# Performance work log

Hardware: AMD Instinct MI355X
Metric: run time of the kernel (lower is better)

The kernel has to match this reference:

```python
"""Hybrid chunk-causal streaming encoder trunk: DEPTH interleaved residual layers.

Layer i uses token mixer (i mod 2): 0 = Mamba-2 SSD mixer, 1 = differential attention.
Every layer is followed by a gated ConvFFN channel mixer. All sub-layers are pre-RMSNorm residual.

Inputs:
  x         (BATCH, SEQ, D_MODEL) float32  residual stream
  positions (BATCH, SEQ) int32             absolute frame positions (stream offset + index)
  plus per-layer parameters (see setup_inputs)
Output:
  (BATCH, SEQ, D_MODEL) float32
"""
import math
import jax, jax.numpy as jnp
from jax import lax

D_MODEL = 1024
BATCH = 8
SEQ = 2048
DEPTH = 4

CHUNK = 64
N_MIXERS = 2
N_SSD_LAYERS = (DEPTH + 1) // 2
N_ATTN_LAYERS = DEPTH // 2
EPS = 1e-6

SSD_EXPAND = 2
SSD_D_INNER = SSD_EXPAND * D_MODEL
SSD_HEAD_DIM = 64
SSD_HEADS = SSD_D_INNER // SSD_HEAD_DIM
SSD_GROUPS = 4
SSD_HEADS_PER_GROUP = SSD_HEADS // SSD_GROUPS
SSD_STATE = 128
SSD_CONV = 4
SSD_CONV_CH = SSD_D_INNER + 2 * SSD_GROUPS * SSD_STATE
SSD_IN = SSD_D_INNER + SSD_CONV_CH + SSD_HEADS

ATTN_HEADS = 8
ATTN_HEAD_DIM = D_MODEL // ATTN_HEADS // 2
ATTN_V_DIM = 2 * ATTN_HEAD_DIM
ATTN_IN = 3 * D_MODEL
ROPE_THETA = 500000.0
ROPE_DIM = ATTN_HEAD_DIM // 4
Q_BLOCK = 128

D_FF = 2816
FFN_CONV = 3


def rmsnorm(x, g):
    xf = x.astype(jnp.float32)
    y = xf * lax.rsqrt(jnp.mean(xf * xf, axis=-1, keepdims=True) + EPS)
    return (y * g).astype(x.dtype)


def causal_dwconv(x, w, b):
    k_width = w.shape[0]
    s = x.shape[1]
    xp = jnp.pad(x, ((0, 0), (k_width - 1, 0), (0, 0)))
    y = b
    for k in range(k_width):
        y = y + w[k] * xp[:, k:k + s]
    return y


def rope_tables(positions):
    inv_freq = ROPE_THETA ** (-jnp.arange(0, ROPE_DIM, 2, dtype=jnp.float32) / ROPE_DIM)
    ang = positions.astype(jnp.float32)[..., None] * inv_freq
    return jnp.cos(ang), jnp.sin(ang)


def apply_partial_rope(t, cos, sin):
    half = ROPE_DIM // 2
    c = cos[:, :, None, None, :]
    s = sin[:, :, None, None, :]
    tf = t.astype(jnp.float32)
    x1, x2, rest = tf[..., :half], tf[..., half:ROPE_DIM], tf[..., ROPE_DIM:]
    out = jnp.concatenate([x1 * c - x2 * s, x2 * c + x1 * s, rest], axis=-1)
    return out.astype(t.dtype)


def ssd_mixer(xn, in_w, conv_w, conv_b, dt_bias, a_log, d_skip, norm_g, out_w):
    b, s, _ = xn.shape
    nc = s // CHUNK
    G, R, P, N = SSD_GROUPS, SSD_HEADS_PER_GROUP, SSD_HEAD_DIM, SSD_STATE
    proj = xn @ in_w
    z = proj[..., :SSD_D_INNER]
    xbc = proj[..., SSD_D_INNER:SSD_D_INNER + SSD_CONV_CH]
    dt = proj[..., SSD_D_INNER + SSD_CONV_CH:]
    xbc = jax.nn.silu(causal_dwconv(xbc, conv_w, conv_b))
    xs = xbc[..., :SSD_D_INNER].reshape(b, nc, CHUNK, G, R, P)
    Bm = xbc[..., SSD_D_INNER:SSD_D_INNER + G * N].reshape(b, nc, CHUNK, G, N)
    Cm = xbc[..., SSD_D_INNER + G * N:].reshape(b, nc, CHUNK, G, N)
    dt = jax.nn.softplus(dt + dt_bias).reshape(b, nc, CHUNK, G, R)
    a = -jnp.exp(a_log).reshape(G, R)
    dA = (dt * a).transpose(0, 3, 4, 1, 2)
    x_dt = xs * dt[..., None]
    a_cs = jnp.cumsum(dA, axis=-1)
    seg = a_cs[..., :, None] - a_cs[..., None, :]
    tril = jnp.tril(jnp.ones((CHUNK, CHUNK), dtype=bool))
    lmat = jnp.where(tril, jnp.exp(jnp.where(tril, seg, -jnp.inf)), 0.0)
    cb = jnp.einsum("bclgn,bcsgn->bgcls", Cm, Bm)
    y_diag = jnp.einsum("bgrcls,bcsgrp->bclgrp", cb[:, :, None] * lmat, x_dt)
    decay = jnp.exp(a_cs[..., -1:] - a_cs)
    states = jnp.einsum("bclgn,bgrcl,bclgrp->cbgrpn", Bm, decay, x_dt)
    chunk_decay = jnp.exp(a_cs[..., -1]).transpose(3, 0, 1, 2)

    def step(h, inp):
        st, dec = inp
        return dec[..., None, None] * h + st, h

    _, h_in = lax.scan(step, jnp.zeros_like(states[0]), (states, chunk_decay))
    y_off = jnp.einsum("bclgn,cbgrpn,bgrcl->bclgrp", Cm, h_in, jnp.exp(a_cs))
    y = y_diag + y_off + xs * d_skip.reshape(G, R)[:, :, None]
    y = y.reshape(b, s, SSD_D_INNER)
    yg = (y * jax.nn.silu(z)).reshape(b, s, G, SSD_D_INNER // G)
    yg = rmsnorm(yg, 1.0).reshape(b, s, SSD_D_INNER) * norm_g
    return yg.astype(xn.dtype) @ out_w


def diff_attention(xn, cos, sin, in_w, q_norm_g, k_norm_g, lq1, lk1, lq2, lk2,
                   subln_g, out_w, lambda_init):
    b, s, _ = xn.shape
    H, HD = ATTN_HEADS, ATTN_HEAD_DIM
    proj = xn @ in_w
    q = proj[..., :D_MODEL].reshape(b, s, H, 2, HD)
    k = proj[..., D_MODEL:2 * D_MODEL].reshape(b, s, H, 2, HD)
    v = proj[..., 2 * D_MODEL:].reshape(b, s, H, ATTN_V_DIM)
    q = apply_partial_rope(rmsnorm(q, q_norm_g), cos, sin)
    k = apply_partial_rope(rmsnorm(k, k_norm_g), cos, sin)
    lam = (jnp.exp(jnp.sum(lq1.astype(jnp.float32) * lk1.astype(jnp.float32)))
           - jnp.exp(jnp.sum(lq2.astype(jnp.float32) * lk2.astype(jnp.float32)))
           + lambda_init)
    scale = 1.0 / math.sqrt(HD)
    outs = []
    for blk in range(s // Q_BLOCK):
        q0, q1 = blk * Q_BLOCK, (blk + 1) * Q_BLOCK
        qb = q[:, q0:q1]
        kc = k[:, :q1]
        vc = v[:, :q1]
        sc = jnp.einsum("bqhcd,bkhcd->bhcqk", qb, kc).astype(jnp.float32) * scale
        q_chunk = (q0 + jnp.arange(Q_BLOCK)) // CHUNK
        k_chunk = jnp.arange(q1) // CHUNK
        allowed = k_chunk[None, :] <= q_chunk[:, None]
        sc = jnp.where(allowed, sc, -jnp.inf)
        p = jax.nn.softmax(sc, axis=-1)
        attn = p[:, :, 0] - lam * p[:, :, 1]
        outs.append(jnp.einsum("bhqk,bkhe->bqhe", attn.astype(v.dtype), vc))
    o = jnp.concatenate(outs, axis=1)
    o = rmsnorm(o, subln_g) * (1.0 - lambda_init)
    return o.reshape(b, s, H * ATTN_V_DIM).astype(xn.dtype) @ out_w


def conv_ffn(xn, up_w, conv_w, conv_b, down_w):
    h = causal_dwconv(xn @ up_w, conv_w, conv_b)
    g, u = h[..., :D_FF], h[..., D_FF:]
    return (jax.nn.silu(g) * u) @ down_w


def setup_inputs(seed: int = 0) -> dict:
    key = jax.random.key(seed)
    ks = jax.random.split(key, 32)
    f32 = jnp.float32

    def nrm(k, shape, std):
        return jax.random.normal(k, shape, f32) * std

    def gain(k, shape):
        return 1.0 + 0.05 * jax.random.normal(k, shape, f32)

    out_scale = 1.0 / math.sqrt(2 * DEPTH)
    x = jax.random.normal(ks[0], (BATCH, SEQ, D_MODEL), f32)
    start = jax.random.randint(ks[1], (BATCH,), 0, 64) * CHUNK
    positions = (start[:, None] + jnp.arange(SEQ)[None, :]).astype(jnp.int32)
    dt0 = jnp.exp(jax.random.uniform(ks[6], (N_SSD_LAYERS, SSD_HEADS), f32,
                                     math.log(0.001), math.log(0.1)))
    return {
        "x": x,
        "positions": positions,
        "norm_mix_g": gain(ks[2], (DEPTH, D_MODEL)),
        "norm_ffn_g": gain(ks[3], (DEPTH, D_MODEL)),
        "ssd_in_w": nrm(ks[4], (N_SSD_LAYERS, D_MODEL, SSD_IN), D_MODEL ** -0.5),
        "ssd_conv_w": nrm(ks[5], (N_SSD_LAYERS, SSD_CONV, SSD_CONV_CH), SSD_CONV ** -0.5),
        "ssd_conv_b": nrm(ks[7], (N_SSD_LAYERS, SSD_CONV_CH), 0.02),
        "ssd_dt_bias": dt0 + jnp.log(-jnp.expm1(-dt0)),
        "ssd_a_log": jnp.log(jax.random.uniform(ks[8], (N_SSD_LAYERS, SSD_HEADS), f32, 1.0, 16.0)),
        "ssd_d": gain(ks[9], (N_SSD_LAYERS, SSD_HEADS)),
        "ssd_norm_g": gain(ks[10], (N_SSD_LAYERS, SSD_D_INNER)),
        "ssd_out_w": nrm(ks[11], (N_SSD_LAYERS, SSD_D_INNER, D_MODEL), SSD_D_INNER ** -0.5 * out_scale),
        "attn_in_w": nrm(ks[12], (N_ATTN_LAYERS, D_MODEL, ATTN_IN), D_MODEL ** -0.5),
        "attn_q_norm_g": gain(ks[13], (N_ATTN_LAYERS, ATTN_HEAD_DIM)),
        "attn_k_norm_g": gain(ks[14], (N_ATTN_LAYERS, ATTN_HEAD_DIM)),
        "attn_lq1": nrm(ks[15], (N_ATTN_LAYERS, ATTN_HEAD_DIM), 0.1),
        "attn_lk1": nrm(ks[16], (N_ATTN_LAYERS, ATTN_HEAD_DIM), 0.1),
        "attn_lq2": nrm(ks[17], (N_ATTN_LAYERS, ATTN_HEAD_DIM), 0.1),
        "attn_lk2": nrm(ks[18], (N_ATTN_LAYERS, ATTN_HEAD_DIM), 0.1),
        "attn_subln_g": gain(ks[19], (N_ATTN_LAYERS, ATTN_V_DIM)),
        "attn_out_w": nrm(ks[20], (N_ATTN_LAYERS, D_MODEL, D_MODEL), D_MODEL ** -0.5 * out_scale),
        "ffn_up_w": nrm(ks[21], (DEPTH, D_MODEL, 2 * D_FF), D_MODEL ** -0.5),
        "ffn_conv_w": nrm(ks[22], (DEPTH, FFN_CONV, 2 * D_FF), FFN_CONV ** -0.5),
        "ffn_conv_b": nrm(ks[23], (DEPTH, 2 * D_FF), 0.02),
        "ffn_down_w": nrm(ks[24], (DEPTH, D_FF, D_MODEL), D_FF ** -0.5 * out_scale),
    }


def reference(x, positions, norm_mix_g, norm_ffn_g,
              ssd_in_w, ssd_conv_w, ssd_conv_b, ssd_dt_bias, ssd_a_log, ssd_d,
              ssd_norm_g, ssd_out_w,
              attn_in_w, attn_q_norm_g, attn_k_norm_g, attn_lq1, attn_lk1,
              attn_lq2, attn_lk2, attn_subln_g, attn_out_w,
              ffn_up_w, ffn_conv_w, ffn_conv_b, ffn_down_w):
    cos, sin = rope_tables(positions)
    for i in range(DEPTH):
        j = i // N_MIXERS
        h = rmsnorm(x, norm_mix_g[i])
        if i % N_MIXERS == 0:
            x = x + ssd_mixer(h, ssd_in_w[j], ssd_conv_w[j], ssd_conv_b[j],
                              ssd_dt_bias[j], ssd_a_log[j], ssd_d[j],
                              ssd_norm_g[j], ssd_out_w[j])
        else:
            lambda_init = 0.8 - 0.6 * math.exp(-0.3 * i)
            x = x + diff_attention(h, cos, sin, attn_in_w[j], attn_q_norm_g[j],
                                   attn_k_norm_g[j], attn_lq1[j], attn_lk1[j],
                                   attn_lq2[j], attn_lk2[j], attn_subln_g[j],
                                   attn_out_w[j], lambda_init)
        h = rmsnorm(x, norm_ffn_g[i])
        x = x + conv_ffn(h, ffn_up_w[i], ffn_conv_w[i], ffn_conv_b[i], ffn_down_w[i])
    return x
```

## Files before the change

kernel.hip:

```cpp
#include <hip/hip_runtime.h>
#include <stdint.h>
#include <math.h>
#include <cstdio>
namespace pg8 {
#define PG8_LAS __attribute__((address_space(3)))
typedef unsigned short bf16_t;
typedef short bf16x8 __attribute__((ext_vector_type(8)));
typedef float f32x4 __attribute__((ext_vector_type(4)));
typedef unsigned u32x4 __attribute__((ext_vector_type(4)));
typedef unsigned u32x2 __attribute__((ext_vector_type(2)));
constexpr int BM = 256, BK = 64, HALF = 128, HTB = HALF * BK * 2  , STAGE_BYTES = 8 * HTB, NXCD = 8, WGM = 8;

__host__ __device__ __forceinline__ int lds_byte(int r, int c) { const int st = (r >> 4) * 2 + (c >> 5), rr = r & 15, cc = c & 31, ob = rr * 64 + cc * 2; return st * 1024 + (ob ^ (((ob >> 9) & 1) << 5)); }
__host__ __device__ __forceinline__ void stage_rc(int b, int& R, int& C) { const int st = b / 1024, sb = b % 1024, swz = sb ^ (((sb >> 9) & 1) << 5); R = (st >> 1) * 16 + swz / 64; C = (st & 1) * 32 + (swz % 64) / 2; }
__host__ __device__ __forceinline__ int perm32(int rho) { const int n = rho >> 4, i = rho & 15; return 8 * (i >> 2) + 4 * n + (i & 3); }

struct Unit { int pm, pn; };
struct Gemm { const bf16_t* A; const bf16_t* Bt; int lda, K, a_stride, a_off; };

struct StaticOrder {
    int nM, nN, nwg, G, c;
    __host__ __device__ void init(int nM_, int nN_, int G_, int c_) { nM = nM_; nN = nN_; nwg = nM * nN; G = G_; c = c_; }
    __host__ __device__ bool next(int i, Unit& u) const {
        const long L = (long)i * G + c; if (L >= nwg) return false;
// ... 821 lines not shown
                hacc0 = __builtin_amdgcn_mfma_f32_32x32x16_bf16(a, bb, hacc0, 0, 0, 0);
                hacc1 = __builtin_amdgcn_mfma_f32_32x32x16_bf16(a, cc, hacc1, 0, 0, 0);
            }
#pragma unroll
            for (int q4 = 0; q4 < 4; ++q4) {
                const int n0 = 32 * wid + 8 * q4 + 4 * hi;
                u32x2 w0, w1; w0.x = cvtpk(hacc0[4 * q4 + 0], hacc0[4 * q4 + 1]); w0.y = cvtpk(hacc0[4 * q4 + 2], hacc0[4 * q4 + 3]);
                w1.x = cvtpk(hacc1[4 * q4 + 0], hacc1[4 * q4 + 1]); w1.y = cvtpk(hacc1[4 * q4 + 2], hacc1[4 * q4 + 3]);
                *(SC_LAS u32x2*)(lds + L_H + r32 * 256 + (((n0 >> 3) ^ (r32 & 15)) << 4) + (n0 & 7) * 2) = w0;
                *(SC_LAS u32x2*)(lds + L_H + (32 + r32) * 256 + (((n0 >> 3) ^ (r32 & 15)) << 4) + (n0 & 7) * 2) = w1;
            }
        }
        SC_BAR();
        {
            const SC_LAS float* yr = (const SC_LAS float*)(lds + L_Y) + orow * 68 + ocg * 8;
            const f32x4 y0 = *(const SC_LAS f32x4*)yr, y1 = *(const SC_LAS f32x4*)(yr + 4);
            float yv[8];
#pragma unroll
            for (int i = 0; i < 4; ++i) {
                const float ya = (i < 2) ? y0[2 * i] : y1[2 * i - 4], yb = (i < 2) ? y0[2 * i + 1] : y1[2 * i - 3];
                yv[2 * i] = (ya + dsk * lo16(xcur[i])) * lo16(zcur[i]); yv[2 * i + 1] = (yb + dsk * hi16(xcur[i])) * hi16(zcur[i]);
            }
            float ss = 0.f;
#pragma unroll
            for (int i = 0; i < 8; ++i) ss += yv[i] * yv[i];
            ss += __shfl_xor(ss, 1); ss += __shfl_xor(ss, 2); ss += __shfl_xor(ss, 4);
            if (ocg == 0) P.ssqp[(rowb + t0 + orow) * 32 + h] = ss;
            u32x4 w; w.x = cvtpk(yv[0], yv[1]); w.y = cvtpk(yv[2], yv[3]); w.z = cvtpk(yv[4], yv[5]); w.w = cvtpk(yv[6], yv[7]);
            if (!P.dry) *(u32x4*)(P.zp + (rowb + t0 + orow) * 2048 + h * 64 + ocg * 8) = w;
        }
    }
    __syncthreads();
#undef SC_LOAD
}
}
namespace mk {
#define GAS __attribute__((address_space(1)))
#define LAS __attribute__((address_space(3)))
typedef unsigned short bf16;
typedef unsigned v4u __attribute__((ext_vector_type(4)));
typedef float f32x4 __attribute__((ext_vector_type(4)));
typedef GAS unsigned gu32;
#define RLX_AGENT __ATOMIC_RELAXED, __HIP_MEMORY_SCOPE_AGENT
constexpr int NWAVES = 8;
constexpr int M = 16384, D = 1024, SEQ = 2048, NB = 8;
constexpr int SSD_NP = 5376, SSD_IN = 5152, SSD_DI = 2048, SSD_LD = 5120;
constexpr int AT_IN = 3072, DFF = 2816;
constexpr size_t MiB = 1u << 20;
constexpr size_t WS_CTL = 0, CTL_ZERO_BYTES = 64 * 1024;
constexpr size_t WS_CONST = 64 * 1024;
constexpr size_t WS_SSQ = 1 * MiB;
constexpr size_t WS_ROPE = 2 * MiB;
constexpr size_t WS_DT = 3 * MiB;
constexpr size_t WS_SSQP = 5 * MiB;
constexpr size_t WS_CP = 1 * MiB + 512 * 1024;
constexpr size_t WS_W = 7 * MiB;
constexpr size_t W_SSD_IN = 0, W_SSD_IN_SZ = (size_t)SSD_NP * D * 2;
constexpr size_t W_SSD_OUT = W_SSD_IN + 2 * W_SSD_IN_SZ, W_SSD_OUT_SZ = (size_t)D * SSD_DI * 2;
constexpr size_t W_AT_IN = W_SSD_OUT + 2 * W_SSD_OUT_SZ, W_AT_IN_SZ = (size_t)AT_IN * D * 2;
constexpr size_t W_AT_OUT = W_AT_IN + 2 * W_AT_IN_SZ, W_AT_OUT_SZ = (size_t)D * D * 2;
constexpr size_t W_UP = W_AT_OUT + 2 * W_AT_OUT_SZ, W_UP_SZ = (size_t)2 * DFF * D * 2;
constexpr size_t W_DOWN = W_UP + 4 * W_UP_SZ, W_DOWN_SZ = (size_t)D * DFF * 2;
constexpr size_t W_TOTAL = W_DOWN + 4 * W_DOWN_SZ;
constexpr size_t WS_XB = ((WS_W + W_TOTAL + MiB - 1) / MiB) * MiB;
constexpr size_t XB_PAD_FRONT = 4 * D * 2, XB_BYTES = (size_t)(M + 260) * D * 2;
constexpr size_t WS_BIG = ((WS_XB + XB_BYTES + MiB - 1) / MiB) * MiB;
constexpr size_t BIG_BYTES = (size_t)M * SSD_LD * 2;
constexpr size_t WS_DBG = WS_BIG + BIG_BYTES;
constexpr size_t WS_END = WS_DBG;
static_assert(WS_END <= 352 * MiB, "workspace map exceeds the guaranteed 352 MiB");
constexpr int CW_BAR = 1024;
constexpr int RING_BYTES = 131072, EPI_OFF = RING_BYTES, EPI_BYTES = 26624, MISC_OFF = EPI_OFF + EPI_BYTES;
constexpr int LDS_BYTES = 158720;
static_assert(MISC_OFF + 1024 <= LDS_BYTES && attn::LDS_BYTES <= RING_BYTES && scan::LDS_BYTES <= RING_BYTES, "LDS map");

#define LDS_WAIT() asm volatile("s_waitcnt lgkmcnt(0)" ::: "memory")
__device__ __forceinline__ unsigned f2bf(float f) { unsigned u = __builtin_bit_cast(unsigned, f); return (u + 0x7fffu + ((u >> 16) & 1u)) >> 16; }
__device__ __forceinline__ unsigned pk2(float lo, float hi) { return f2bf(lo) | (f2bf(hi) << 16); }

#define XB_TMO      128
#define XB_XCNT(j)  (256  + 64 * (j))
#define XB_XSUB(j)  (1280 + 64 * (j))
#define XB_XGEN(j)  (2304 + 64 * (j))
#define XB_TOP      3328
#define XB_TOPGEN   3392
#define XCD_BAR_WORDS 3456
#define XB_SPIN_CAP (1u << 20)
__device__ __forceinline__ unsigned xb_ld(unsigned* p)              { return __hip_atomic_load(p, __ATOMIC_RELAXED, __HIP_MEMORY_SCOPE_AGENT); }
__device__ __forceinline__ unsigned xb_add(unsigned* p, unsigned v) { return __hip_atomic_fetch_add(p, v, __ATOMIC_RELAXED, __HIP_MEMORY_SCOPE_AGENT); }
__device__ __forceinline__ unsigned xb_xcc_id() { return (unsigned)__builtin_amdgcn_s_getreg((3 << 11) | 20) & 0xFu; }
#define XB_SPIN(cond, bar) do { unsigned _sp = 0; while (cond) { __builtin_amdgcn_s_sleep(1); \
    if ((++_sp & 255u) == 0u) { if (xb_ld(&(bar)[XB_TMO])) break; if (_sp > XB_SPIN_CAP) { atomicAdd(&(bar)[XB_TMO], 1u); break; } } } } while (0)
struct XcdBarrier { unsigned* bar; unsigned x; volatile LAS unsigned* st; };
__device__ __forceinline__ XcdBarrier xcd_barrier_post(unsigned* bar, volatile LAS unsigned* st) {
    XcdBarrier b; b.bar = bar; b.x = xb_xcc_id(); b.st = st;
    if (threadIdx.x == 0) (void)xb_add(&bar[XB_XCNT(b.x)], 1u);
    return b;
}
__device__ __forceinline__ void xcd_barrier_complete(unsigned* bar, unsigned x, unsigned& nloc, unsigned& nx) {
    const unsigned G = gridDim.x * gridDim.y * gridDim.z;
    unsigned sum, cnt, mine, sp = 0u;
    for (;;) {
        sum = 0u; cnt = 0u; mine = 0u;
#pragma unroll
        for (unsigned j = 0; j < 16; ++j) { const unsigned c = xb_ld(&bar[XB_XCNT(j)]); sum += c; cnt += (c > 0u) ? 1u : 0u; mine = (j == x) ? c : mine; }
        if (sum == G) break;
        __builtin_amdgcn_s_sleep(1);
        if ((++sp & 255u) == 0u) { if (xb_ld(&bar[XB_TMO])) break; if (sp > XB_SPIN_CAP) { atomicAdd(&bar[XB_TMO], 1u); break; } }
    }
    nloc = mine > 0u ? mine : 1u; nx = cnt > 0u ? cnt : 1u;
}
__device__ __forceinline__ void xcd_barrier(const XcdBarrier& b) {
    asm volatile("s_waitcnt vmcnt(0)" ::: "memory");
    __syncthreads();
    if (threadIdx.x == 0) {
        unsigned* bar = b.bar; asm volatile("" : "+s"(bar));
        __builtin_amdgcn_s_waitcnt(0);
        unsigned nloc = b.st[0], nx = b.st[1];
        if (nloc == 0u) { xcd_barrier_complete(bar, b.x, nloc, nx); b.st[0] = nloc; b.st[1] = nx; }
        const unsigned old = xb_add(&bar[XB_XSUB(b.x)], 1u);
        const unsigned gen = old / nloc;
        if (old + 1u == (gen + 1u) * nloc) {
            __builtin_amdgcn_fence(__ATOMIC_RELEASE, "agent");
            asm volatile("s_waitcnt vmcnt(0)" ::: "memory");
            const unsigned og = xb_add(&bar[XB_TOP], 1u);
            const unsigned tg = og / nx;
            if (og + 1u == (tg + 1u) * nx) xb_add(&bar[XB_TOPGEN], 1u);
            else XB_SPIN(xb_ld(&bar[XB_TOPGEN]) == tg, bar);
            __builtin_amdgcn_fence(__ATOMIC_ACQUIRE, "agent");
            xb_add(&bar[XB_XGEN(b.x)], 1u);
            asm volatile("s_waitcnt vmcnt(0)" ::: "memory");
        } else {
            XB_SPIN(xb_ld(&bar[XB_XGEN(b.x)]) == gen, bar);
            __builtin_amdgcn_fence(__ATOMIC_ACQUIRE, "agent");
            asm volatile("s_waitcnt vmcnt(0)" ::: "memory");
        }
    }
    __syncthreads();
}

__device__ __forceinline__ unsigned long long ldarg(LAS unsigned long long* AP, int i) {
    asm volatile("" : "+s"(i));
    const unsigned long long v = AP[i];
    return ((unsigned long long)(unsigned)__builtin_amdgcn_readfirstlane((int)(v >> 32)) << 32) | (unsigned long long)(unsigned)__builtin_amdgcn_readfirstlane((int)v);
}
struct Args { const void* in[25]; float* out; unsigned char* ws; int ph_lo, ph_hi; int dbg, pad; };

__device__ __forceinline__ float wave_sum(float v) {
#pragma unroll
    for (int o = 1; o < 64; o <<= 1) v += __shfl_xor(v, o);
    return v;
}
template <class RowMap>
__device__ __forceinline__ void transpose_item(const float* W, int K, int N, const float* gain, int gmask, float gscale, bf16* WT, const RowMap& rm, LAS float* scr, int item, int lane) {
    const int nblk = N / 32, kb = item / nblk, nb = item % nblk, k0 = 64 * kb, n0 = 32 * nb;
    {
        const int rs = lane >> 3, c4 = lane & 7;
        f32x4 v[8]; float gv[8];
#pragma unroll
        for (int i = 0; i < 8; ++i) { const int kk = 8 * i + rs; v[i] = *(const f32x4*)(W + (size_t)(k0 + kk) * N + n0 + 4 * c4); gv[i] = gain ? gain[(k0 + kk) & gmask] * gscale : 1.0f; }
#pragma unroll
        for (int i = 0; i < 8; ++i) { const int kk = 8 * i + rs; LAS float* d = scr + kk * 33 + 4 * c4; d[0] = v[i][0] * gv[i]; d[1] = v[i][1] * gv[i]; d[2] = v[i][2] * gv[i]; d[3] = v[i][3] * gv[i]; }
    }
    LDS_WAIT(); asm volatile("" ::: "memory");
    const int c = lane & 7;
#pragma unroll
    for (int j = 0; j < 4; ++j) { const int n = (lane >> 3) + 8 * j; const LAS float* s = scr + (8 * c) * 33 + n;
        v4u o; o.x = pk2(s[0 * 33], s[1 * 33]); o.y = pk2(s[2 * 33], s[3 * 33]); o.z = pk2(s[4 * 33], s[5 * 33]); o.w = pk2(s[6 * 33], s[7 * 33]);
        *(GAS v4u*)(WT + (size_t)rm(n0 + n) * K + k0 + 8 * c) = o; }
    LDS_WAIT(); asm volatile("" ::: "memory");
}
struct RowId { __device__ __forceinline__ int operator()(int n) const { return n; } };
struct RowUp { __device__ __forceinline__ int operator()(int n) const { const int u = n >= DFF, ch = u ? n - DFF : n; return (ch >> 7) * 256 + u * 128 + (ch & 127); } };

__global__ void __launch_bounds__(NWAVES * 64, 2) mega_fwd(Args args) {
    extern __shared__ __attribute__((aligned(16))) unsigned char lds_raw[];
    LAS unsigned char* lds = (LAS unsigned char*)lds_raw;
    volatile LAS unsigned* MISC = (volatile LAS unsigned*)(lds + MISC_OFF);
    const int G = gridDim.x; const int bx = blockIdx.x; const int vcu = (G % 8 == 0) ? (bx % 8) * (G / 8) + bx / 8 : bx;
    gu32* ctl = (gu32*)(args.ws + WS_CTL);
    if (threadIdx.x < 64) MISC[threadIdx.x] = 0u;
    __syncthreads();
    XcdBarrier bar = xcd_barrier_post((unsigned*)ctl + CW_BAR, MISC + 8);
#define GRID_BAR() xcd_barrier(bar)
    LAS unsigned long long* AP = (LAS unsigned long long*)(lds + MISC_OFF + 256);
    if (threadIdx.x < 27) AP[threadIdx.x] = ((const unsigned long long*)&args)[threadIdx.x];
    __syncthreads();
#define ARGP(T, i) ((T)(GAS void*)ldarg(AP, i))
#define x_in   ARGP(const float*, 0)
#define pos    ARGP(const int*, 1)
#define nmg    ARGP(const float*, 2)
#define nfg    ARGP(const float*, 3)
#define s_inw  ARGP(const float*, 4)
#define s_cw   ARGP(const float*, 5)
#define s_cb   ARGP(const float*, 6)
#define s_dtb  ARGP(const float*, 7)
#define s_alog ARGP(const float*, 8)
#define s_d    ARGP(const float*, 9)
#define s_ng   ARGP(const float*, 10)
#define s_ow   ARGP(const float*, 11)
#define a_inw  ARGP(const float*, 12)
#define a_qg   ARGP(const float*, 13)
#define a_kg   ARGP(const float*, 14)
#define a_lq1  ARGP(const float*, 15)
#define a_lk1  ARGP(const float*, 16)
#define a_lq2  ARGP(const float*, 17)
#define a_lk2  ARGP(const float*, 18)
#define a_sg   ARGP(const float*, 19)
#define a_ow   ARGP(const float*, 20)
#define f_uw   ARGP(const float*, 21)
#define f_cw   ARGP(const float*, 22)
#define f_cb   ARGP(const float*, 23)
#define f_dw   ARGP(const float*, 24)
#define xout   ARGP(float*, 25)
#define ws     ARGP(unsigned char*, 26)
#define cst    ((float*)(ws + WS_CONST))
#define SSQ    ((float*)(ws + WS_SSQ))
#define ROPE   ((float*)(ws + WS_ROPE))
#define DT     ((float*)(ws + WS_DT))
#define SSQP   ((float*)(ws + WS_SSQP))
#define Wb     ((bf16*)(ws + WS_W))
#define XB     ((bf16*)(ws + WS_XB + XB_PAD_FRONT))
#define BIG    ((bf16*)(ws + WS_BIG))
#define CPT    ((float*)(ws + WS_CP))
#define ZPL    ((bf16*)(ws + WS_BIG))
#define XBCPL  ((bf16*)(ws + WS_BIG + (size_t)M * SSD_DI * 2))
    const int lo = args.ph_lo, hi = args.ph_hi;
    int phase = 0;
#define IN_PHASE() (phase >= lo && phase < hi)
#define END_PHASE(ty) do { if (IN_PHASE() && phase + 1 < hi) GRID_BAR(); ++phase; } while (0)
#ifndef PROBE_EPI_MODE
#define PROBE_EPI_MODE 0
#endif
#ifdef PROBE_DUP
#define REP_BEGIN(ty) _Pragma("unroll") for (int rep_ = ((ty) == PROBE_DUP ? 0 : 1); rep_ < 2; ++rep_) { const int dry = (rep_ == 0);
#define REP_END() if (dry) GRID_BAR(); }
#else
#define REP_BEGIN(ty) { const int dry = 0;
#define REP_END() }
#endif

    if (IN_PHASE()) { REP_BEGIN(0)
        int tid = threadIdx.x; asm volatile("" : "+v"(tid));
        const int lane = tid & 63, wave = __builtin_amdgcn_readfirstlane(tid >> 6);
        LAS float* scr = (LAS float*)(lds + wave * 16384);
        const int gw = vcu * NWAVES + wave, NGW = G * NWAVES;
        constexpr int I_SI = (D / 64) * (SSD_IN / 32), I_SO = (SSD_DI / 64) * (D / 32), I_AI = (D / 64) * (AT_IN / 32), I_AO = (D / 64) * (D / 32), I_UP = (D / 64) * (2 * DFF / 32), I_DN = (DFF / 64) * (D / 32);
        constexpr int NITEMS = 2 * I_SI + 2 * I_SO + 2 * I_AI + 2 * I_AO + 4 * I_UP + 4 * I_DN;
        for (int it = gw; it < NITEMS; it += NGW) {
            int r = it;
            if (r < 2 * I_SI) { const int j = r / I_SI; transpose_item(s_inw + (size_t)j * D * SSD_IN, D, SSD_IN, nmg + (2 * j) * D, 1023, 1.0f, (bf16*)((char*)Wb + W_SSD_IN + j * W_SSD_IN_SZ), RowId(), scr, r % I_SI, lane); continue; } r -= 2 * I_SI;
            if (r < 2 * I_SO) { const int j = r / I_SO; transpose_item(s_ow + (size_t)j * SSD_DI * D, SSD_DI, D, s_ng + j * SSD_DI, 2047, 1.0f, (bf16*)((char*)Wb + W_SSD_OUT + j * W_SSD_OUT_SZ), RowId(), scr, r % I_SO, lane); continue; } r -= 2 * I_SO;
            if (r < 2 * I_AI) { const int j = r / I_AI; transpose_item(a_inw + (size_t)j * D * AT_IN, D, AT_IN, nmg + (2 * j + 1) * D, 1023, 1.0f, (bf16*)((char*)Wb + W_AT_IN + j * W_AT_IN_SZ), RowId(), scr, r % I_AI, lane); continue; } r -= 2 * I_AI;
            if (r < 2 * I_AO) { const int j = r / I_AO; const float li = 0.8f - 0.6f * expf(-0.3f * (float)(2 * j + 1));
                transpose_item(a_ow + (size_t)j * D * D, D, D, a_sg + j * 128, 127, 1.0f - li, (bf16*)((char*)Wb + W_AT_OUT + j * W_AT_OUT_SZ), RowId(), scr, r % I_AO, lane); continue; } r -= 2 * I_AO;
            if (r < 4 * I_UP) { const int j = r / I_UP; transpose_item(f_uw + (size_t)j * D * 2 * DFF, D, 2 * DFF, nfg + j * D, 1023, 1.0f, (bf16*)((char*)Wb + W_UP + j * W_UP_SZ), RowUp(), scr, r % I_UP, lane); continue; } r -= 4 * I_UP;
            { const int j = r / I_DN; transpose_item(f_dw + (size_t)j * DFF * D, DFF, D, nullptr, 0, 1.0f, (bf16*)((char*)Wb + W_DOWN + j * W_DOWN_SZ), RowId(), scr, r % I_DN, lane); }
        }
        for (int j = 0; j < 2; ++j) { v4u* p = (v4u*)((char*)Wb + W_SSD_IN + j * W_SSD_IN_SZ + (size_t)SSD_IN * D * 2); const int n16 = (SSD_NP - SSD_IN) * D * 2 / 16;
            for (int i = vcu * 512 + tid; i < n16; i += G * 512) p[i] = (v4u){0u, 0u, 0u, 0u}; }
        { v4u* p = (v4u*)(ws + WS_XB); for (int i = vcu * 512 + tid; i < (int)(XB_PAD_FRONT / 16); i += G * 512) p[i] = (v4u){0u, 0u, 0u, 0u};
          v4u* q = (v4u*)((char*)XB + (size_t)M * D * 2); for (int i = vcu * 512 + tid; i < 256 * D * 2 / 16; i += G * 512) q[i] = (v4u){0u, 0u, 0u, 0u}; }
        for (int m = gw; m < M; m += NGW) {
            const f32x4* xr = (const f32x4*)(x_in + (size_t)m * D) + lane; float s = 0.f;
            unsigned long long* o8 = (unsigned long long*)(XB + (size_t)m * D) + lane;
#pragma unroll
            for (int j = 0; j < 4; ++j) { const f32x4 v = xr[64 * j]; s += (v[0] * v[0] + v[1] * v[1]) + (v[2] * v[2] + v[3] * v[3]); o8[64 * j] = (unsigned long long)pk2(v[0], v[1]) | ((unsigned long long)pk2(v[2], v[3]) << 32); }
            s = wave_sum(s);
            if (lane < 4) SSQ[(size_t)m * 4 + lane] = (lane == 0) ? s : 0.f;
            if (lane >= 16 && lane < 32) { const int i = lane & 7; const float invf = powf(500000.0f, -(float)(2 * i) / 16.0f); const float ang = (float)pos[m] * invf; ROPE[(size_t)m * 16 + (lane - 16)] = (lane < 24) ? cosf(ang) : sinf(ang); }
        }
        for (int i = vcu * 512 + tid; i < 2 * SSD_NP; i += G * 512) {
            const int j = i / SSD_NP, c = i % SSD_NP; float pb = 0.f, p0 = 0.f, p1 = 0.f, p2 = 0.f, p3 = 0.f;
            if (c < 2048) p3 = 1.f;
            else if (c < 5120) { const int ch = c - 2048; const float* w = s_cw + (size_t)j * 4 * 3072; pb = s_cb[(size_t)j * 3072 + ch]; p0 = w[ch]; p1 = w[3072 + ch]; p2 = w[2 * 3072 + ch]; p3 = w[3 * 3072 + ch]; }
            else if (c < 5152) { pb = s_dtb[j * 32 + (c - 5120)]; p3 = 1.f; }
            float* t = CPT + (size_t)j * 5 * SSD_NP; t[c] = pb; t[SSD_NP + c] = p0; t[2 * SSD_NP + c] = p1; t[3 * SSD_NP + c] = p2; t[4 * SSD_NP + c] = p3;
        }
        if (bx == 0 && wave == 0) {
            for (int j = 0; j < 2; ++j) {
                float mq = fabsf(a_qg[j * 64 + lane]), mkk = fabsf(a_kg[j * 64 + lane]);
                float d1 = a_lq1[j * 64 + lane] * a_lk1[j * 64 + lane], d2 = a_lq2[j * 64 + lane] * a_lk2[j * 64 + lane];
#pragma unroll
                for (int o = 1; o < 64; o <<= 1) { mq = fmaxf(mq, __shfl_xor(mq, o)); mkk = fmaxf(mkk, __shfl_xor(mkk, o)); d1 += __shfl_xor(d1, o); d2 += __shfl_xor(d2, o); }
                const float li = 0.8f - 0.6f * expf(-0.3f * (float)(2 * j + 1));
                if (lane == 0) { cst[j] = mq * mkk * 64.0f * 0.125f * 1.4426950408889634f * 1.002f + 0.01f; cst[2 + j] = expf(d1) - expf(d2) + li; }
            }
        }
    REP_END() }
    END_PHASE(0);

    for (int layer = 0; layer < 4; ++layer) {
        const int j = layer >> 1;
        const float* xsrc = (layer == 0) ? x_in : xout;
        if ((layer & 1) == 0) {
            if (IN_PHASE()) { REP_BEGIN(1)
                pg8::Gemm g{XB, (const bf16*)((const char*)Wb + W_SSD_IN + j * W_SSD_IN_SZ), D, D, 253, -3};
                pg8::StaticOrder S; S.init(65, SSD_NP / 256, G, bx);
                epi::EpiSsdConv E{ZPL, XBCPL, DT, SSQ, CPT + (size_t)j * 5 * SSD_NP};
                pg8::gemm_phase(lds, lds + EPI_OFF, g, S, E);
            REP_END() }
            END_PHASE(1);
            if (IN_PHASE()) { REP_BEGIN(2)
                scan::Params sp{XBCPL, ZPL, DT, s_alog + j * 32, s_d + j * 32, SSQP, dry};
                for (int u = vcu; u < NB * 32; u += G) scan::unit(sp, u >> 5, u & 31, (LAS char*)lds);
            REP_END() }
            END_PHASE(2);
            if (IN_PHASE()) { REP_BEGIN(4)
                pg8::Gemm g{ZPL, (const bf16*)((const char*)Wb + W_SSD_OUT + j * W_SSD_OUT_SZ), SSD_DI, SSD_DI, 256, 0};
                pg8::StaticOrder S; S.init(M / 256, D / 256, G, bx);
                epi::EpiResidualG E{xsrc, xout, XB, SSQ, SSQP, dry};
                pg8::gemm_phase(lds, lds + EPI_OFF, g, S, E);
            REP_END() }
            END_PHASE(4);
        } else {
            if (IN_PHASE()) { REP_BEGIN(5)
                pg8::Gemm g{XB, (const bf16*)((const char*)Wb + W_AT_IN + j * W_AT_IN_SZ), D, D, 256, 0};
                pg8::StaticOrder S; S.init(M / 256, AT_IN / 256, G, bx);
                epi::EpiQKV E{BIG, SSQ, a_qg + j * 64, a_kg + j * 64, ROPE};
                pg8::gemm_phase(lds, lds + EPI_OFF, g, S, E);
            REP_END() }
            END_PHASE(5);
            if (IN_PHASE()) { REP_BEGIN(6)
                attn::Params ap{BIG, cst[j], cst[2 + j], dry};
                for (int pi = vcu; pi < 512; pi += G) {
                    const int bh = pi >> 3, s = pi & 7;
                    attn::unit(ap, bh >> 3, bh & 7, s, (LAS char*)lds);
                    attn::unit(ap, bh >> 3, bh & 7, 15 - s, (LAS char*)lds);
                }
            REP_END() }
            END_PHASE(6);
            if (IN_PHASE()) { REP_BEGIN(7)
                pg8::Gemm g{BIG, (const bf16*)((const char*)Wb + W_AT_OUT + j * W_AT_OUT_SZ), AT_IN, D, 256, 0};
                pg8::StaticOrder S; S.init(M / 256, D / 256, G, bx);
                epi::EpiResidual E{xsrc, xout, XB, SSQ, dry};
                pg8::gemm_phase(lds, lds + EPI_OFF, g, S, E);
            REP_END() }
            END_PHASE(7);
        }
        if (IN_PHASE()) { REP_BEGIN(8)
            pg8::Gemm g{XB, (const bf16*)((const char*)Wb + W_UP + layer * W_UP_SZ), D, D, 254, -2};
            pg8::StaticOrder S; S.init(65, 2 * DFF / 256, G, bx);
            epi::EpiConvGate E{BIG, SSQ, f_cw + (size_t)layer * 3 * 2 * DFF, f_cb + (size_t)layer * 2 * DFF, dry * PROBE_EPI_MODE};
            pg8::gemm_phase(lds, lds + EPI_OFF, g, S, E);
        REP_END() }
        END_PHASE(8);
        if (IN_PHASE()) { REP_BEGIN(9)
            pg8::Gemm g{BIG, (const bf16*)((const char*)Wb + W_DOWN + layer * W_DOWN_SZ), DFF, DFF, 256, 0};
            pg8::StaticOrder S; S.init(M / 256, D / 256, G, bx);
            epi::EpiResidual E{xout, xout, XB, SSQ, dry};
            pg8::gemm_phase(lds, lds + EPI_OFF, g, S, E);
        REP_END() }
        END_PHASE(9);
    }
#ifdef PROBE_EXTRA_BARS
    for (int i_ = 0; i_ < PROBE_EXTRA_BARS; ++i_) GRID_BAR();
#endif
}
#undef x_in
#undef pos
#undef nmg
#undef nfg
#undef s_inw
#undef s_cw
#undef s_cb
#undef s_dtb
#undef s_alog
#undef s_d
#undef s_ng
#undef s_ow
#undef a_inw
#undef a_qg
#undef a_kg
#undef a_lq1
#undef a_lk1
#undef a_lq2
#undef a_lk2
#undef a_sg
#undef a_ow
#undef f_uw
#undef f_cw
#undef f_cb
#undef f_dw
#undef xout
#undef ws
#undef cst
#undef SSQ
#undef ROPE
#undef DT
#undef SSQP
#undef Wb
#undef XB
#undef BIG
#undef CPT
#undef ZPL
#undef XBCPL
#undef ARGP
constexpr int N_PHASES = 1 + 2 * 5 + 2 * 5;

static int g_grid = 0;
static void launch(void* const* d_in, float* d_out, void* d_ws, int ph_lo, int ph_hi, hipStream_t stream) {
    if (g_grid == 0) {
        int dev = 0, cus = 0;
        if (hipGetDevice(&dev) != hipSuccess || hipDeviceGetAttribute(&cus, hipDeviceAttributeMultiprocessorCount, dev) != hipSuccess) { fprintf(stderr, "device query failed\n"); g_grid = -1; return; }
        if (hipFuncSetAttribute((const void*)mega_fwd, hipFuncAttributeMaxDynamicSharedMemorySize, LDS_BYTES) != hipSuccess) { fprintf(stderr, "hipFuncSetAttribute failed\n"); g_grid = -1; return; }
        int per_cu = 0;
        (void)hipOccupancyMaxActiveBlocksPerMultiprocessor(&per_cu, (const void*)mega_fwd, NWAVES * 64, LDS_BYTES);
        (void)hipGetLastError();
        g_grid = cus;
        fprintf(stderr, "mega_fwd: %d CUs, occupancy query %d per CU\n", cus, per_cu);
    }
    if (g_grid < 0) return;
    (void)hipMemsetAsync((char*)d_ws + WS_CTL, 0, CTL_ZERO_BYTES, stream);
    Args a{};
    for (int i = 0; i < 25; ++i) a.in[i] = d_in[i];
    a.out = d_out; a.ws = (unsigned char*)d_ws; a.ph_lo = ph_lo; a.ph_hi = ph_hi;
    void* params[] = {&a};
    hipError_t e = hipLaunchCooperativeKernel((const void*)mega_fwd, dim3(g_grid), dim3(NWAVES * 64), params, LDS_BYTES, stream);
    if (e != hipSuccess) fprintf(stderr, "cooperative launch failed: %s (grid %d)\n", hipGetErrorString(e), g_grid);
}
}
extern "C" void kernel_launch(void* const* d_in, const int* in_sizes, int n_in, void* d_out, int out_size, void* d_ws, size_t ws_size, hipStream_t stream) {
    (void)in_sizes; (void)n_in; (void)out_size; (void)ws_size;
    mk::launch(d_in, (float*)d_out, d_ws, 0, mk::N_PHASES, stream);
}
```

Measured before the change: 2.796 ms.

## Defer weight conversions into idle workgroups of tail-imbalanced GEMM phases

Phase 0 previously transposed and converted every layer's weights to bf16 up front. Now it converts only the first SSD input matrix. The remaining conversions run inside the wave-quantization tails of later GEMM phases, on workgroups that would otherwise sit idle (the SSD in-proj and FFN up-proj phases, 65-row tiles). The transpose helper also now handles two items per call, loading both before the LDS round-trips to add memory-level parallelism. The risk is uneven tail work lengthening those phases, and the code must ensure each weight is converted before the phase that first uses it.

```diff
diff --git a/kernel.hip b/kernel.hip
--- a/kernel.hip
+++ b/kernel.hip
@@ -997,23 +997,30 @@
     return v;
 }
 template <class RowMap>
-__device__ __forceinline__ void transpose_item(const float* W, int K, int N, const float* gain, int gmask, float gscale, bf16* WT, const RowMap& rm, LAS float* scr, int item, int lane) {
-    const int nblk = N / 32, kb = item / nblk, nb = item % nblk, k0 = 64 * kb, n0 = 32 * nb;
-    {
-        const int rs = lane >> 3, c4 = lane & 7;
-        f32x4 v[8]; float gv[8];
-#pragma unroll
-        for (int i = 0; i < 8; ++i) { const int kk = 8 * i + rs; v[i] = *(const f32x4*)(W + (size_t)(k0 + kk) * N + n0 + 4 * c4); gv[i] = gain ? gain[(k0 + kk) & gmask] * gscale : 1.0f; }
-#pragma unroll
-        for (int i = 0; i < 8; ++i) { const int kk = 8 * i + rs; LAS float* d = scr + kk * 33 + 4 * c4; d[0] = v[i][0] * gv[i]; d[1] = v[i][1] * gv[i]; d[2] = v[i][2] * gv[i]; d[3] = v[i][3] * gv[i]; }
-    }
-    LDS_WAIT(); asm volatile("" ::: "memory");
-    const int c = lane & 7;
-#pragma unroll
-    for (int j = 0; j < 4; ++j) { const int n = (lane >> 3) + 8 * j; const LAS float* s = scr + (8 * c) * 33 + n;
-        v4u o; o.x = pk2(s[0 * 33], s[1 * 33]); o.y = pk2(s[2 * 33], s[3 * 33]); o.z = pk2(s[4 * 33], s[5 * 33]); o.w = pk2(s[6 * 33], s[7 * 33]);
-        *(GAS v4u*)(WT + (size_t)rm(n0 + n) * K + k0 + 8 * c) = o; }
-    LDS_WAIT(); asm volatile("" ::: "memory");
+__device__ __forceinline__ void transpose_item(const float* W, int K, int N, const float* gain, int gmask, float gscale, bf16* WT, const RowMap& rm, LAS float* scr, int item, int item2, int lane) {
+    const int nblk = N / 32, rs = lane >> 3, c4 = lane & 7, c = lane & 7;
+    f32x4 va[8], vb[8]; float ga[8], gb[8];
+    const int kA = 64 * (item / nblk), nA = 32 * (item % nblk);
+    const int it2 = item2 < 0 ? item : item2; const int kB = 64 * (it2 / nblk), nB = 32 * (it2 % nblk);
+#pragma unroll
+    for (int i = 0; i < 8; ++i) { const int kk = 8 * i + rs; va[i] = *(const f32x4*)(W + (size_t)(kA + kk) * N + nA + 4 * c4); ga[i] = gain ? gain[(kA + kk) & gmask] * gscale : 1.0f; }
+    if (item2 >= 0) {
+#pragma unroll
+        for (int i = 0; i < 8; ++i) { const int kk = 8 * i + rs; vb[i] = *(const f32x4*)(W + (size_t)(kB + kk) * N + nB + 4 * c4); gb[i] = gain ? gain[(kB + kk) & gmask] * gscale : 1.0f; }
+    }
+#pragma unroll
+    for (int h = 0; h < 2; ++h) {
+        if (h == 1 && item2 < 0) break;
+        const int k0 = h ? kB : kA, n0 = h ? nB : nA;
+#pragma unroll
+        for (int i = 0; i < 8; ++i) { const int kk = 8 * i + rs; LAS float* d = scr + kk * 33 + 4 * c4; const f32x4 v = h ? vb[i] : va[i]; const float g = h ? gb[i] : ga[i]; d[0] = v[0] * g; d[1] = v[1] * g; d[2] = v[2] * g; d[3] = v[3] * g; }
+        LDS_WAIT(); asm volatile("" ::: "memory");
+#pragma unroll
+        for (int j = 0; j < 4; ++j) { const int n = (lane >> 3) + 8 * j; const LAS float* sp = scr + (8 * c) * 33 + n;
+            v4u o; o.x = pk2(sp[0 * 33], sp[1 * 33]); o.y = pk2(sp[2 * 33], sp[3 * 33]); o.z = pk2(sp[4 * 33], sp[5 * 33]); o.w = pk2(sp[6 * 33], sp[7 * 33]);
+            *(GAS v4u*)(WT + (size_t)rm(n0 + n) * K + k0 + 8 * c) = o; }
+        LDS_WAIT(); asm volatile("" ::: "memory");
+    }
 }
 struct RowId { __device__ __forceinline__ int operator()(int n) const { return n; } };
 struct RowUp { __device__ __forceinline__ int operator()(int n) const { const int u = n >= DFF, ch = u ? n - DFF : n; return (ch >> 7) * 256 + u * 128 + (ch & 127); } };
@@ -1070,6 +1077,25 @@
 #define CPT    ((float*)(ws + WS_CP))
 #define ZPL    ((bf16*)(ws + WS_BIG))
 #define XBCPL  ((bf16*)(ws + WS_BIG + (size_t)M * SSD_DI * 2))
+#define CONV_MATRIX(kind_, idx_, worker_, nworkers_) do { \
+        int tid_ = threadIdx.x; asm volatile("" : "+v"(tid_)); const int lane_ = tid_ & 63, wave_ = __builtin_amdgcn_readfirstlane(tid_ >> 6); \
+        LAS float* scr_ = (LAS float*)(lds + wave_ * 16384); const int j_ = (idx_); \
+        constexpr int I_SI = (D / 64) * (SSD_IN / 32), I_SO = (SSD_DI / 64) * (D / 32), I_AI = (D / 64) * (AT_IN / 32), I_AO = (D / 64) * (D / 32), I_UP = (D / 64) * (2 * DFF / 32), I_DN = (DFF / 64) * (D / 32); \
+        if ((kind_) == 0) { for (int it = (worker_); it < I_SI; it += 2 * (nworkers_)) transpose_item(s_inw + (size_t)j_ * D * SSD_IN, D, SSD_IN, nmg + (2 * j_) * D, 1023, 1.0f, (bf16*)((char*)Wb + W_SSD_IN + j_ * W_SSD_IN_SZ), RowId(), scr_, it, (it + (nworkers_) < I_SI) ? it + (nworkers_) : -1, lane_); \
+            v4u* p_ = (v4u*)((char*)Wb + W_SSD_IN + j_ * W_SSD_IN_SZ + (size_t)SSD_IN * D * 2); const int n16_ = (SSD_NP - SSD_IN) * D * 2 / 16; \
+            unsigned z_ = 0u; asm volatile("" : "+v"(z_)); for (int i = (worker_) * 64 + lane_; i < n16_; i += (nworkers_) * 64) p_[i] = (v4u){z_, z_, z_, z_}; } \
+        else if ((kind_) == 1) { for (int it = (worker_); it < I_SO; it += 2 * (nworkers_)) transpose_item(s_ow + (size_t)j_ * SSD_DI * D, SSD_DI, D, s_ng + j_ * SSD_DI, 2047, 1.0f, (bf16*)((char*)Wb + W_SSD_OUT + j_ * W_SSD_OUT_SZ), RowId(), scr_, it, (it + (nworkers_) < I_SO) ? it + (nworkers_) : -1, lane_); } \
+        else if ((kind_) == 2) { for (int it = (worker_); it < I_AI; it += 2 * (nworkers_)) transpose_item(a_inw + (size_t)j_ * D * AT_IN, D, AT_IN, nmg + (2 * j_ + 1) * D, 1023, 1.0f, (bf16*)((char*)Wb + W_AT_IN + j_ * W_AT_IN_SZ), RowId(), scr_, it, (it + (nworkers_) < I_AI) ? it + (nworkers_) : -1, lane_); } \
+        else if ((kind_) == 3) { const float li_ = 0.8f - 0.6f * expf(-0.3f * (float)(2 * j_ + 1)); \
+            for (int it = (worker_); it < I_AO; it += 2 * (nworkers_)) transpose_item(a_ow + (size_t)j_ * D * D, D, D, a_sg + j_ * 128, 127, 1.0f - li_, (bf16*)((char*)Wb + W_AT_OUT + j_ * W_AT_OUT_SZ), RowId(), scr_, it, (it + (nworkers_) < I_AO) ? it + (nworkers_) : -1, lane_); } \
+        else if ((kind_) == 4) { for (int it = (worker_); it < I_UP; it += 2 * (nworkers_)) transpose_item(f_uw + (size_t)j_ * D * 2 * DFF, D, 2 * DFF, nfg + j_ * D, 1023, 1.0f, (bf16*)((char*)Wb + W_UP + j_ * W_UP_SZ), RowUp(), scr_, it, (it + (nworkers_) < I_UP) ? it + (nworkers_) : -1, lane_); } \
+        else { for (int it = (worker_); it < I_DN; it += 2 * (nworkers_)) transpose_item(f_dw + (size_t)j_ * DFF * D, DFF, D, nullptr, 0, 1.0f, (bf16*)((char*)Wb + W_DOWN + j_ * W_DOWN_SZ), RowId(), scr_, it, (it + (nworkers_) < I_DN) ? it + (nworkers_) : -1, lane_); } \
+    } while (0)
+#define RUN_FILL(fid_, nwg_) do { const int idle0_ = (nwg_) % G; if (bx >= idle0_ && idle0_ > 0) { \
+        const int wk_ = (bx - idle0_) * NWAVES + __builtin_amdgcn_readfirstlane((int)threadIdx.x >> 6), nwk_ = (G - idle0_) * NWAVES; \
+          \
+        unsigned long long code_ = (fid_) == 0 ? 0xff3020504010ull : (fid_) == 1 ? 0xff5141ull : (fid_) == 2 ? 0xff1101ull : (fid_) == 3 ? 0xff31215242ull : 0xff5343ull; \
+        for (;;) { const int e_ = (int)(code_ & 0xffu); if (e_ == 0xff) break; code_ >>= 8; CONV_MATRIX(e_ >> 4, e_ & 15, wk_, nwk_); } } } while (0)
     const int lo = args.ph_lo, hi = args.ph_hi;
     int phase = 0;
 #define IN_PHASE() (phase >= lo && phase < hi)
@@ -1090,22 +1116,10 @@
         const int lane = tid & 63, wave = __builtin_amdgcn_readfirstlane(tid >> 6);
         LAS float* scr = (LAS float*)(lds + wave * 16384);
         const int gw = vcu * NWAVES + wave, NGW = G * NWAVES;
-        constexpr int I_SI = (D / 64) * (SSD_IN / 32), I_SO = (SSD_DI / 64) * (D / 32), I_AI = (D / 64) * (AT_IN / 32), I_AO = (D / 64) * (D / 32), I_UP = (D / 64) * (2 * DFF / 32), I_DN = (DFF / 64) * (D / 32);
-        constexpr int NITEMS = 2 * I_SI + 2 * I_SO + 2 * I_AI + 2 * I_AO + 4 * I_UP + 4 * I_DN;
-        for (int it = gw; it < NITEMS; it += NGW) {
-            int r = it;
-            if (r < 2 * I_SI) { const int j = r / I_SI; transpose_item(s_inw + (size_t)j * D * SSD_IN, D, SSD_IN, nmg + (2 * j) * D, 1023, 1.0f, (bf16*)((char*)Wb + W_SSD_IN + j * W_SSD_IN_SZ), RowId(), scr, r % I_SI, lane); continue; } r -= 2 * I_SI;
-            if (r < 2 * I_SO) { const int j = r / I_SO; transpose_item(s_ow + (size_t)j * SSD_DI * D, SSD_DI, D, s_ng + j * SSD_DI, 2047, 1.0f, (bf16*)((char*)Wb + W_SSD_OUT + j * W_SSD_OUT_SZ), RowId(), scr, r % I_SO, lane); continue; } r -= 2 * I_SO;
-            if (r < 2 * I_AI) { const int j = r / I_AI; transpose_item(a_inw + (size_t)j * D * AT_IN, D, AT_IN, nmg + (2 * j + 1) * D, 1023, 1.0f, (bf16*)((char*)Wb + W_AT_IN + j * W_AT_IN_SZ), RowId(), scr, r % I_AI, lane); continue; } r -= 2 * I_AI;
-            if (r < 2 * I_AO) { const int j = r / I_AO; const float li = 0.8f - 0.6f * expf(-0.3f * (float)(2 * j + 1));
-                transpose_item(a_ow + (size_t)j * D * D, D, D, a_sg + j * 128, 127, 1.0f - li, (bf16*)((char*)Wb + W_AT_OUT + j * W_AT_OUT_SZ), RowId(), scr, r % I_AO, lane); continue; } r -= 2 * I_AO;
-            if (r < 4 * I_UP) { const int j = r / I_UP; transpose_item(f_uw + (size_t)j * D * 2 * DFF, D, 2 * DFF, nfg + j * D, 1023, 1.0f, (bf16*)((char*)Wb + W_UP + j * W_UP_SZ), RowUp(), scr, r % I_UP, lane); continue; } r -= 4 * I_UP;
-            { const int j = r / I_DN; transpose_item(f_dw + (size_t)j * DFF * D, DFF, D, nullptr, 0, 1.0f, (bf16*)((char*)Wb + W_DOWN + j * W_DOWN_SZ), RowId(), scr, r % I_DN, lane); }
-        }
-        for (int j = 0; j < 2; ++j) { v4u* p = (v4u*)((char*)Wb + W_SSD_IN + j * W_SSD_IN_SZ + (size_t)SSD_IN * D * 2); const int n16 = (SSD_NP - SSD_IN) * D * 2 / 16;
-            for (int i = vcu * 512 + tid; i < n16; i += G * 512) p[i] = (v4u){0u, 0u, 0u, 0u}; }
-        { v4u* p = (v4u*)(ws + WS_XB); for (int i = vcu * 512 + tid; i < (int)(XB_PAD_FRONT / 16); i += G * 512) p[i] = (v4u){0u, 0u, 0u, 0u};
-          v4u* q = (v4u*)((char*)XB + (size_t)M * D * 2); for (int i = vcu * 512 + tid; i < 256 * D * 2 / 16; i += G * 512) q[i] = (v4u){0u, 0u, 0u, 0u}; }
+        CONV_MATRIX(0, 0, gw, NGW);
+        { unsigned z_ = 0u; asm volatile("" : "+v"(z_));
+          v4u* p = (v4u*)(ws + WS_XB); for (int i = vcu * 512 + tid; i < (int)(XB_PAD_FRONT / 16); i += G * 512) p[i] = (v4u){z_, z_, z_, z_};
+          v4u* q = (v4u*)((char*)XB + (size_t)M * D * 2); for (int i = vcu * 512 + tid; i < 256 * D * 2 / 16; i += G * 512) q[i] = (v4u){z_, z_, z_, z_}; }
         for (int m = gw; m < M; m += NGW) {
             const f32x4* xr = (const f32x4*)(x_in + (size_t)m * D) + lane; float s = 0.f;
             unsigned long long* o8 = (unsigned long long*)(XB + (size_t)m * D) + lane;
@@ -1144,6 +1158,7 @@
                 pg8::StaticOrder S; S.init(65, SSD_NP / 256, G, bx);
                 epi::EpiSsdConv E{ZPL, XBCPL, DT, SSQ, CPT + (size_t)j * 5 * SSD_NP};
                 pg8::gemm_phase(lds, lds + EPI_OFF, g, S, E);
+                RUN_FILL(layer == 0 ? 0 : 3, 65 * (SSD_NP / 256));
             REP_END() }
             END_PHASE(1);
             if (IN_PHASE()) { REP_BEGIN(2)
@@ -1188,6 +1203,7 @@
             pg8::StaticOrder S; S.init(65, 2 * DFF / 256, G, bx);
             epi::EpiConvGate E{BIG, SSQ, f_cw + (size_t)layer * 3 * 2 * DFF, f_cb + (size_t)layer * 2 * DFF, dry * PROBE_EPI_MODE};
             pg8::gemm_phase(lds, lds + EPI_OFF, g, S, E);
+            if (layer < 3) RUN_FILL(layer == 0 ? 1 : (layer == 1 ? 2 : 4), 65 * (2 * DFF / 256));
         REP_END() }
         END_PHASE(8);
         if (IN_PHASE()) { REP_BEGIN(9)
@@ -1202,6 +1218,8 @@
     for (int i_ = 0; i_ < PROBE_EXTRA_BARS; ++i_) GRID_BAR();
 #endif
 }
+#undef CONV_MATRIX
+#undef RUN_FILL
 #undef x_in
 #undef pos
 #undef nmg
```

Measured after the change: 2.729 ms. 2.4% less time.
